# Performance work log

Hardware: AMD Instinct MI355X
Metric: run time of the kernel (lower is better)

The kernel has to match this reference:

```python
import math
import jax
import jax.numpy as jnp
from jax import lax
import numpy as np

D_MODEL = 1024
BATCH = 2
SEQ = 8192
DEPTH = 4

GRID_W = 64
CTX_LEN = 256
N_MOD = 9
N_NORMS = 6
D_FF = 2816
MACARON_W = 0.5
NORM_EPS = 1e-6
NEG_INF = -1e30

HY_CH = 256
HY_ORDER = 2
HY_EMB = 33
HY_FILT = 64
HY_SHORT = 3
HY_TARGET = 1e-2
HY_FAST = 0.3
HY_SLOW = 1.5

RW_HEADS = 6
RW_HD = 64
RW_W = RW_HEADS * RW_HD
RW_DECAY_LORA = 64
RW_AAA_LORA = 64
RW_GATE_LORA = 128
RW_GN_EPS = 64e-5
ROPE_BASE = 10000.0

NA_HEADS = 6
NA_HD = 64
NA_W = NA_HEADS * NA_HD
WIN_ROWS = 8
WIN_COLS = 16
COL_BLOCK = 16
COL_BAND = 32

MIX_W = HY_CH + RW_W + NA_W
HY_IN = (HY_ORDER + 1) * HY_CH
RW_IN = 3 * RW_W + 2 * RW_DECAY_LORA + 2 * RW_AAA_LORA + RW_GATE_LORA
NA_IN = 3 * NA_W
IN_W = HY_IN + RW_IN + NA_IN


def rmsnorm(x, g):
    xf = x.astype(jnp.float32)
    y = xf * lax.rsqrt(jnp.mean(xf * xf, axis=-1, keepdims=True) + NORM_EPS)
    return (y * g.astype(jnp.float32)).astype(x.dtype)


def modulate(x, shift, scale):
    return x * (1 + scale) + shift


def swiglu(u, w_gu, w_dn):
    gate, up = jnp.split(u @ w_gu, 2, axis=-1)
    return (jax.nn.silu(gate) * up) @ w_dn


def ffn_sublayer(h, shift, scale, gate, g_pre, g_post, w_gu, w_dn):
    u = modulate(rmsnorm(h, g_pre), shift, scale)
    return h + MACARON_W * gate * rmsnorm(swiglu(u, w_gu, w_dn), g_post)


def centred_depthwise_conv(x, w, b):
    k = w.shape[0]
    half = k // 2
    L = x.shape[1]
    xp = jnp.pad(x, ((0, 0), (half, half), (0, 0)))
    return sum(xp[:, j:j + L] * w[j] for j in range(k)) + b


def neighbour_tokens(x):
    xp = jnp.pad(x, ((0, 0), (1, 1), (0, 0)))
    return xp[:, :-2], xp[:, 2:]


def axial_rope_tables(L, hd):
    nf = hd // 4
    t = jnp.arange(L)
    row = (t // GRID_W).astype(jnp.float32)
    col = (t % GRID_W).astype(jnp.float32)
    inv = ROPE_BASE ** (-jnp.arange(nf, dtype=jnp.float32) / nf)
    ang_r = row[:, None] * inv
    ang_c = col[:, None] * inv
    ang = jnp.concatenate([ang_r, ang_r, ang_c, ang_c], axis=-1)
    return jnp.cos(ang), jnp.sin(ang)


def apply_rope(x, cos, sin):
    sh = x.shape
    L, hd = cos.shape
    xa = x.reshape(sh[:-1] + (2, 2, hd // 4))
    rot = jnp.stack([-xa[..., 1, :], xa[..., 0, :]], axis=-2).reshape(sh)
    bshape = (1, L) + (1,) * (x.ndim - 3) + (hd,)
    return (x * cos.reshape(bshape) + rot * sin.reshape(bshape)).astype(x.dtype)


def hyena_filters(L, w1, b1, w2, b2, w3, freq):
    f32 = jnp.float32
    t = jnp.linspace(0.0, 1.0, L, dtype=f32)[:, None]
    bands = (HY_EMB - 1) // 2
    ang = 2.0 * math.pi * jnp.arange(L, dtype=f32)[:, None] / L
    fr = jnp.linspace(1e-4, bands - 1, bands, dtype=f32)[None, :]
    z = jnp.concatenate([t, jnp.cos(fr * ang), -jnp.sin(fr * ang)], axis=-1)
    fq = freq.astype(f32)
    h = jnp.sin(fq * (z @ w1.astype(f32) + b1.astype(f32)))
    h = jnp.sin(fq * (h @ w2.astype(f32) + b2.astype(f32)))
    h = (h @ w3.astype(f32)).reshape(L, HY_ORDER, 2, HY_CH)
    deltas = jnp.abs(jnp.linspace(math.log(HY_TARGET) / HY_SLOW, math.log(HY_TARGET) / HY_FAST, HY_CH, dtype=f32))
    return h * jnp.exp(-t * deltas)[:, None, None, :]


def bidir_long_conv(u, h_fwd, h_bwd, bias):
    L = u.shape[1]
    n = 2 * L
    k = jnp.concatenate([h_fwd, jnp.zeros_like(h_fwd[:1]), h_bwd[:0:-1]], axis=0)
    uf = u.astype(jnp.float32)
    y = jnp.fft.irfft(jnp.fft.rfft(uf, n=n, axis=1) * jnp.fft.rfft(k, n=n, axis=0)[None], n=n, axis=1)[:, :L]
    return (y + uf * bias.astype(jnp.float32)).astype(u.dtype)


def hyena_mixer(p, conv_w, conv_b, filters, bias):
    v, *gates = jnp.split(centred_depthwise_conv(p, conv_w, conv_b), HY_ORDER + 1, axis=-1)
    z = v
    for o, gate in enumerate(gates):
        z = gate * bidir_long_conv(z, filters[:, o, 0], filters[:, o, 1], bias[o])
    return z


def l2_normalize(x):
    xf = x.astype(jnp.float32)
    n = jnp.sqrt(jnp.sum(xf * xf, axis=-1, keepdims=True))
    return (xf / jnp.maximum(n, 1e-12)).astype(x.dtype)


def rwkv_inputs(p, mu, w0, w2, a0, a2, g2, k_k, k_a, rope_cs):
    B, L, _ = p.shape
    prev, nxt = neighbour_tokens(p)
    xs = p + mu[0] * (prev - p) + mu[1] * (nxt - p)
    i1 = 3 * RW_W + 2 * RW_DECAY_LORA
    r, k, v, wd, ad, gd = jnp.split(xs, [RW_W, 2 * RW_W, 3 * RW_W, i1, i1 + 2 * RW_AAA_LORA], axis=-1)
    heads = lambda t: t.reshape(t.shape[:-1] + (RW_HEADS, RW_HD))
    g = jax.nn.sigmoid(gd) @ g2
    wd = jnp.tanh(wd.reshape(B, L, 2, RW_DECAY_LORA))
    logw = -jax.nn.softplus(-(w0 + jnp.einsum('bldr,drc->bldc', wd, w2))) - 0.5
    decay = jnp.exp(-jnp.exp(logw.astype(jnp.float32)))
    a = jax.nn.sigmoid(a0 + jnp.einsum('bldr,drc->bldc', ad.reshape(B, L, 2, RW_AAA_LORA), a2))
    kk = l2_normalize(heads(k * k_k))
    k_dir = heads(k[:, :, None] * (1 + (a - 1) * k_a))
    b = kk[:, :, None] * heads(a)
    r, v = heads(r), heads(v)
    r_s, kk_s, k_s, b_s = r, kk, k_dir, b
    if rope_cs is not None:
        r_s, kk_s, k_s, b_s = (apply_rope(t, rope_cs[0], rope_cs[1]) for t in (r, kk, k_dir, b))
    return (r_s, heads(decay), k_s, v, -kk_s, b_s), (r, k_dir, v, g)


def wkv7_scan(state0, scan_in, d, reverse, emit):
    r, decay, k, v, a, b = scan_in
    seq = tuple(jnp.moveaxis(t.astype(jnp.float32), 1, 0) for t in (r, decay[:, :, d], k[:, :, d], v, a, b[:, :, d]))

    def step(S, inp):
        r_t, w_t, k_t, v_t, a_t, b_t = inp
        sa = jnp.einsum('bhij,bhj->bhi', S, a_t)
        S = S * w_t[:, :, None, :] + sa[..., None] * b_t[:, :, None, :] + v_t[..., None] * k_t[:, :, None, :]
        return S, (jnp.einsum('bhij,bhj->bhi', S, r_t) if emit else None)

    S, ys = lax.scan(step, state0, seq, reverse=reverse)
    return S, (jnp.moveaxis(ys, 0, 1) if emit else None)


def rwkv_output(y_f, y_b, out_in, r_k, ln_w, ln_b):
    r, k_dir, v, g = out_in
    B, L = y_f.shape[:2]
    y = y_f + y_b
    mean = jnp.mean(y, axis=-1, keepdims=True)
    var = jnp.mean(jnp.square(y - mean), axis=-1, keepdims=True)
    y = ((y - mean) * lax.rsqrt(var + RW_GN_EPS)).reshape(B, L, RW_W) * ln_w + ln_b
    bonus = jnp.sum(r[:, :, None] * k_dir * r_k, axis=(2, 4))[..., None] * v
    return (y.astype(g.dtype) + bonus.reshape(B, L, RW_W)) * g


def natten_column_tables():
    ncb = GRID_W // COL_BLOCK
    qcols = np.arange(GRID_W).reshape(ncb, COL_BLOCK)
    win0 = np.clip(qcols - WIN_COLS // 2, 0, GRID_W - WIN_COLS)
    band0 = np.clip(np.arange(ncb) * COL_BLOCK - WIN_COLS // 2, 0, GRID_W - COL_BAND)
    band_cols = band0[:, None] + np.arange(COL_BAND)
    kc = band_cols[:, None, :]
    valid = (kc >= win0[..., None]) & (kc < win0[..., None] + WIN_COLS)
    col_off = np.clip(kc - qcols[..., None] + WIN_COLS - 1, 0, 2 * WIN_COLS - 2)
    return band_cols, valid, col_off


def natten_latent(q, k, v, k_ctx, v_ctx, rpb):
    B, L = q.shape[:2]
    rows = L // GRID_W
    kr = min(WIN_ROWS, rows)
    ncb = GRID_W // COL_BLOCK
    band_cols, valid, col_off = natten_column_tables()
    valid = jnp.asarray(valid)
    grid = lambda t: t.reshape(B, rows, GRID_W, NA_HEADS, NA_HD)
    qg, kg, vg = grid(q), grid(k), grid(v)
    scale = NA_HD ** -0.5
    n_loc = kr * COL_BAND

    def row_block(i):
        start = jnp.clip(i - WIN_ROWS // 2, 0, rows - kr)
        q_i = lax.dynamic_index_in_dim(qg, i, axis=1, keepdims=False).reshape(B, ncb, COL_BLOCK, NA_HEADS, NA_HD)
        k_i = jnp.take(lax.dynamic_slice_in_dim(kg, start, kr, axis=1), band_cols, axis=2)
        v_i = jnp.take(lax.dynamic_slice_in_dim(vg, start, kr, axis=1), band_cols, axis=2)
        row_off = start + jnp.arange(kr) - i + WIN_ROWS - 1
        bias = jnp.transpose(rpb[:, row_off][:, :, col_off], (0, 2, 3, 1, 4))
        s_loc = jnp.einsum('bnqhd,brnkhd->bhnqrk', q_i, k_i).astype(jnp.float32) * scale + bias.astype(jnp.float32)
        s_loc = jnp.where(valid[:, :, None, :], s_loc, NEG_INF)
        s_ctx = jnp.einsum('bnqhd,bchd->bhnqc', q_i, k_ctx).astype(jnp.float32) * scale
        s = jnp.concatenate([s_loc.reshape(B, NA_HEADS, ncb, COL_BLOCK, n_loc), s_ctx], axis=-1)
        p = jax.nn.softmax(s, axis=-1).astype(v.dtype)
        p_loc = p[..., :n_loc].reshape(B, NA_HEADS, ncb, COL_BLOCK, kr, COL_BAND)
        o = jnp.einsum('bhnqrk,brnkhd->bnqhd', p_loc, v_i) + jnp.einsum('bhnqc,bchd->bnqhd', p[..., n_loc:], v_ctx)
        return o.reshape(B, GRID_W, NA_W)

    out = lax.map(row_block, jnp.arange(rows))
    return jnp.moveaxis(out, 0, 1).reshape(B, L, NA_W)


def context_attention(q, k, v):
    B, Lc = q.shape[:2]
    s = jnp.einsum('bqhd,bkhd->bhqk', q, k).astype(jnp.float32) * NA_HD ** -0.5
    p = jax.nn.softmax(s, axis=-1).astype(v.dtype)
    return jnp.einsum('bhqk,bkhd->bqhd', p, v).reshape(B, Lc, NA_W)


# ... rest of the reference not shown
```

## Files before the change

kernel.hip:

```cpp
#include <hip/hip_runtime.h>
#include <hip/hip_cooperative_groups.h>
#include <cstdio>
namespace cg = cooperative_groups;
__device__ __forceinline__ int otid() { int t = threadIdx.x; asm volatile("" : "+v"(t)); return t; }
namespace pg8 {
#define PG8_LAS __attribute__((address_space(3)))
typedef unsigned short bf16_t;
typedef short bf16x8 __attribute__((ext_vector_type(8)));
typedef float f32x4 __attribute__((ext_vector_type(4)));
typedef unsigned u32x4 __attribute__((ext_vector_type(4)));
constexpr int BM = 256, BK = 64, HALF = 128, HTB = HALF * BK * 2  , STAGE_BYTES = 8 * HTB, NXCD = 8, WGM = 8;

__host__ __device__ __forceinline__ int lds_byte(int r, int c) { const int st = (r >> 4) * 2 + (c >> 5), rr = r & 15, cc = c & 31, ob = rr * 64 + cc * 2; return st * 1024 + (ob ^ (((ob >> 9) & 1) << 5)); }
__host__ __device__ __forceinline__ void stage_rc(int b, int& R, int& C) { const int st = b / 1024, sb = b % 1024, swz = sb ^ (((sb >> 9) & 1) << 5); R = (st >> 1) * 16 + swz / 64; C = (st & 1) * 32 + (swz % 64) / 2; }
__host__ __device__ __forceinline__ int perm32(int rho) { const int n = rho >> 4, i = rho & 15; return 8 * (i >> 2) + 4 * n + (i & 3); }

struct Unit { int pm, pn; };
struct Gemm { const bf16_t* A; const bf16_t* Bt; int M, N, K; };
struct StaticOrder {
    int nM, nN, nwg, G, c;
    __host__ __device__ void init(int M, int N, int G_, int c_) { nM = M / BM; nN = N / BM; nwg = nM * nN; G = G_; c = c_; }
    __host__ __device__ bool next(int i, Unit& u) const {
        const long L = (long)i * G + c; if (L >= nwg) return false;
        int wgid = (int)L; { const int q = nwg / NXCD, r = nwg % NXCD, xcd = wgid % NXCD, off = wgid / NXCD; wgid = (xcd < r ? xcd * (q + 1) : r * (q + 1) + (xcd - r) * q) + off; }
        const int nig = WGM * nN, gid = wgid / nig, fm = gid * WGM, gsz = (nM - fm) < WGM ? (nM - fm) : WGM;
        u.pm = fm + ((wgid % nig) % gsz); u.pn = (wgid % nig) / gsz; return true;
    }
    __device__ __forceinline__ void a_ready(const Unit&) const {}
    __device__ __forceinline__ void done(const Unit&) const {}
};
__device__ __forceinline__ unsigned cvt_pk_bf16(float lo, float hi) { unsigned r; asm volatile("v_cvt_pk_bf16_f32 %0, %1, %2" : "=v"(r) : "v"(lo), "v"(hi)); return r; }
template <class Epi, class Sched>
__device__ __forceinline__ void gemm_phase(PG8_LAS unsigned char* lds, const Gemm g, const Sched& S, const Epi& E) {
    const int tid = otid(), wid = __builtin_amdgcn_readfirstlane(tid >> 6), lane = tid & 63, wr = wid >> 2, wc = wid & 3, fr = lane & 15, fq = lane >> 4;
    const int K = g.K, nt = K / BK;
#define PG8_STAMP() do {} while (0)
    unsigned voffA[2], voffB[2];
#pragma unroll
    for (int i = 0; i < 2; ++i) { int R, C; stage_rc(tid * 16 + i * 8192, R, C); const int Rb = Epi::PERM ? ((R & ~31) + perm32(R & 31)) : R;
        voffA[i] = (unsigned)(R * K + C) * 2u; voffB[i] = (unsigned)(Rb * K + C) * 2u; }
    const size_t kstep = (size_t)(BK * 2);
    const size_t hstep = (size_t)HALF * K * 2;
    const size_t tstep = 2 * hstep;
    const unsigned ldsw = (unsigned)wid * 1024u;
    const int aoff = lds_byte(wr * 64 + fr, fq * 8), boff = lds_byte(wc * 32 + fr, fq * 8);
#define PG8_SA(b, h) (((b) * 2 + (h)) * HTB)
#define PG8_SB(b, h) ((4 + (b) * 2 + (h)) * HTB)
#define PG8_STAGE(bufoff, gbase, voff) do { _Pragma("unroll") for (int _i = 0; _i < 2; ++_i) \
        __builtin_amdgcn_global_load_lds((const unsigned*)((const char*)(gbase) + (voff)[_i]), (PG8_LAS unsigned*)(lds + (bufoff) + ldsw + _i * 8192), 16, 0, 0); } while (0)
#define PG8_LDA(dst, b, h) do { _Pragma("unroll") for (int m = 0; m < 4; ++m) _Pragma("unroll") for (int k = 0; k < 2; ++k) dst[m][k] = *(const PG8_LAS bf16x8*)(lds + PG8_SA(b, h) + aoff + m * 2048 + k * 1024); } while (0)
#define PG8_LDB(dst, b, h) do { _Pragma("unroll") for (int n = 0; n < 2; ++n) _Pragma("unroll") for (int k = 0; k < 2; ++k) dst[n][k] = *(const PG8_LAS bf16x8*)(lds + PG8_SB(b, h) + boff + n * 2048 + k * 1024); } while (0)
#define PG8_MMA(ai, bj, At, Bt) do { __builtin_amdgcn_s_setprio(1); _Pragma("unroll") for (int m = 0; m < 4; ++m) _Pragma("unroll") for (int n = 0; n < 2; ++n) _Pragma("unroll") for (int k = 0; k < 2; ++k) \
        acc[ai][bj][m][n] = __builtin_amdgcn_mfma_f32_16x16x32_bf16(Bt[n][k], At[m][k], acc[ai][bj][m][n], 0, 0, 0); __builtin_amdgcn_s_setprio(0); } while (0)
#define PG8_WAIT_V(n) asm volatile("s_waitcnt vmcnt(" #n ")" ::: "memory")
#define PG8_WAIT_L(n) asm volatile("s_waitcnt lgkmcnt(" #n ")" ::: "memory")
#define PG8_BAR __builtin_amdgcn_s_barrier()
#define PG8_SCHED __builtin_amdgcn_sched_barrier(0)
    Unit cur, nxt; int ui = 0;
    if (!S.next(0, cur)) return;
    f32x4 acc[2][2][4][2];
#pragma unroll
    for (int a = 0; a < 2; ++a)
#pragma unroll
        for (int b = 0; b < 2; ++b)
#pragma unroll
            for (int m = 0; m < 4; ++m)
#pragma unroll
                for (int n = 0; n < 2; ++n) acc[a][b][m][n] = (f32x4){0.f, 0.f, 0.f, 0.f};
    bf16x8 At[4][2], B0[2][2], B1[2][2];
    const char* cA = (const char*)g.A + (size_t)cur.pm * tstep; const char* cB = (const char*)g.Bt + (size_t)cur.pn * tstep;
    S.a_ready(cur);
    PG8_STAGE(PG8_SB(0, 0), cB, voffB); PG8_STAGE(PG8_SA(0, 0), cA, voffA); PG8_STAGE(PG8_SB(0, 1), cB + hstep, voffB); PG8_STAGE(PG8_SA(0, 1), cA + hstep, voffA);
    if (wr == 1) PG8_BAR;
    PG8_WAIT_V(4); PG8_BAR;
    PG8_STAGE(PG8_SB(1, 0), cB + kstep, voffB); PG8_STAGE(PG8_SA(1, 0), cA + kstep, voffA); PG8_STAGE(PG8_SB(1, 1), cB + hstep + kstep, voffB);
    PG8_WAIT_V(6); PG8_BAR;
    PG8_STAMP();
    for (;;) {
        const bool has_next = S.next(ui + 1, nxt);
        const char* nA = has_next ? (const char*)g.A + (size_t)nxt.pm * tstep : cA; const char* nB = has_next ? (const char*)g.Bt + (size_t)nxt.pn * tstep : cB;
        for (int t = 0; t < nt; t += 2) {
            const bool last = (t == nt - 2);
            const char* a1 = cA + (size_t)(t + 1) * kstep;
            const char* a2 = last ? nA : cA + (size_t)(t + 2) * kstep; const char* b2 = last ? nB : cB + (size_t)(t + 2) * kstep;
            const char* a3 = a2 + kstep; const char* b3 = b2 + kstep;
            if (last && has_next) S.a_ready(nxt);
            PG8_LDB(B0, 0, 0); PG8_SCHED; PG8_LDA(At, 0, 0); PG8_STAGE(PG8_SA(1, 1), a1 + hstep, voffA);
            PG8_WAIT_L(8); PG8_BAR; PG8_WAIT_L(0); PG8_MMA(0, 0, At, B0); PG8_BAR; PG8_SCHED;
            PG8_LDB(B1, 0, 1); PG8_STAGE(PG8_SB(0, 0), b2, voffB);
            PG8_BAR; PG8_WAIT_L(0); PG8_MMA(0, 1, At, B1); PG8_BAR;
            PG8_LDA(At, 0, 1); PG8_STAGE(PG8_SA(0, 0), a2, voffA);
            PG8_BAR; PG8_WAIT_L(0); PG8_MMA(1, 0, At, B0); PG8_BAR; PG8_SCHED;
            PG8_STAGE(PG8_SB(0, 1), b2 + hstep, voffB);
            PG8_WAIT_V(6); PG8_BAR; PG8_MMA(1, 1, At, B1); PG8_BAR;
            PG8_LDB(B0, 1, 0); PG8_SCHED; PG8_LDA(At, 1, 0); PG8_STAGE(PG8_SA(0, 1), a2 + hstep, voffA);
            PG8_WAIT_L(8); PG8_BAR; PG8_WAIT_L(0); PG8_MMA(0, 0, At, B0); PG8_BAR; PG8_SCHED;
            PG8_LDB(B1, 1, 1); PG8_STAGE(PG8_SB(1, 0), b3, voffB);
            PG8_BAR; PG8_WAIT_L(0); PG8_MMA(0, 1, At, B1); PG8_BAR;
            PG8_LDA(At, 1, 1); PG8_STAGE(PG8_SA(1, 0), a3, voffA);
            PG8_BAR; PG8_WAIT_L(0); PG8_MMA(1, 0, At, B0); PG8_BAR; PG8_SCHED;
            PG8_STAGE(PG8_SB(1, 1), b3 + hstep, voffB);
            PG8_WAIT_V(6); PG8_BAR; PG8_MMA(1, 1, At, B1); PG8_BAR;
        }
        PG8_STAMP();
        if constexpr (!Epi::AFTER_DRAIN) { E(acc, cur, wr, wc, fr, fq); S.done(cur); }
        PG8_STAMP();
        if (!has_next) break;
#pragma unroll
        for (int a = 0; a < 2; ++a)
#pragma unroll
            for (int b = 0; b < 2; ++b)
#pragma unroll
                for (int m = 0; m < 4; ++m)
#pragma unroll
                    for (int n = 0; n < 2; ++n) acc[a][b][m][n] = (f32x4){0.f, 0.f, 0.f, 0.f};
        cur = nxt; cA = nA; cB = nB; ++ui;
    }
    PG8_WAIT_V(0);
    if (wr == 0) PG8_BAR;
    PG8_BAR;
    if constexpr (Epi::AFTER_DRAIN) { E.fused(acc, cur, wr, wc, fr, fq, lds, wid, lane); S.done(cur); }
    PG8_STAMP();
#undef PG8_STAMP
#undef PG8_SA
#undef PG8_SB
#undef PG8_STAGE
#undef PG8_LDA
#undef PG8_LDB
#undef PG8_MMA
#undef PG8_WAIT_V
#undef PG8_WAIT_L
#undef PG8_BAR
#undef PG8_SCHED
}
}
#define LAS __attribute__((address_space(3)))
#define XB_TMO      128
#define XB_XCNT(j)  (256  + 64 * (j))
#define XB_XSUB(j)  (1280 + 64 * (j))
#define XB_XGEN(j)  (2304 + 64 * (j))
#define XB_TOP      3328
#define XB_TOPGEN   3392
#define XCD_BAR_WORDS 3456
#define XB_SPIN_CAP (1u << 18)

__device__ __forceinline__ unsigned xb_ld(unsigned* p)              { return __hip_atomic_load(p, __ATOMIC_RELAXED, __HIP_MEMORY_SCOPE_AGENT); }
__device__ __forceinline__ unsigned xb_add(unsigned* p, unsigned v) { return __hip_atomic_fetch_add(p, v, __ATOMIC_RELAXED, __HIP_MEMORY_SCOPE_AGENT); }
__device__ __forceinline__ unsigned xb_xcc_id() { return (unsigned)__builtin_amdgcn_s_getreg((3 << 11) | 20) & 0xFu; }
#define XB_SPIN(cond, bar) do { unsigned _sp = 0; while (cond) { __builtin_amdgcn_s_sleep(1); \
// ... 77 lines not shown
constexpr size_t WS_WLORA = WS_WOUT + (size_t)D * D * 2;
constexpr size_t WS_H = WS_WLORA + (size_t)2048 * 384 * 2;
constexpr size_t WS_U = WS_H + (size_t)T * D * 4;
constexpr size_t WS_S = WS_U + (size_t)T * D * 2;
constexpr size_t WS_Y = WS_S;
constexpr size_t WS_ACT = WS_Y + (size_t)T * D * 4;
constexpr size_t WS_FFN_END = WS_ACT + (size_t)T * DFF * 2;
constexpr size_t WS_PHY = WS_S;
constexpr size_t WS_PRW = WS_PHY + (size_t)T * HY_IN * 2;
constexpr size_t WS_YDIR = WS_PRW;
constexpr size_t WS_PNA = WS_PRW + (size_t)T * RW_IN * 2;
constexpr size_t WS_ALORA = WS_PNA + (size_t)T * NA_IN * 2;
constexpr size_t WS_DECAY = WS_ALORA + (size_t)T * 384 * 2;
constexpr size_t WS_LORAO = WS_DECAY + (size_t)2 * T * 384 * 4;
constexpr size_t WS_E = WS_LORAO;
constexpr size_t WS_ZP = WS_E + (size_t)24 * SEQ * 64 * 2;
constexpr size_t WS_GATE = WS_LORAO + (size_t)T * 1536 * 2;
static_assert(WS_ZP + (size_t)24 * 33 * 2 * 4096 * 4 <= WS_GATE, "E + ZP must fit in the LORAO region");
constexpr size_t WS_RS = WS_GATE + (size_t)T * 384 * 2;
constexpr size_t WS_KKS = WS_RS + (size_t)T * 384 * 2;
constexpr size_t WS_VS = WS_KKS + (size_t)T * 384 * 2;
constexpr size_t WS_KS = WS_VS + (size_t)T * 384 * 2;
constexpr size_t WS_BS = WS_KS + (size_t)2 * T * 384 * 2;
constexpr size_t WS_BONUS = WS_BS + (size_t)2 * T * 384 * 2;
constexpr size_t WS_FILT = al256(WS_BONUS + (size_t)T * 6 * 4);
constexpr size_t WS_FILTC = WS_FILT + (size_t)1024 * SEQ * 2;
constexpr size_t WS_SPEC = WS_FILTC + (size_t)1024 * CTX * 2;
constexpr size_t WS_Z1 = WS_SPEC + (size_t)512 * NFFT * 8;
constexpr size_t WS_VTL = WS_Z1 + (size_t)HYC * NB * SEQ * 4;
constexpr size_t WS_VTC = WS_VTL + (size_t)NB * 6 * 64 * SEQ * 2;
constexpr size_t WS_MIX_END = WS_VTC + (size_t)NB * 6 * 64 * CTX * 2;
constexpr size_t WS_BAR = al256(WS_MIX_END > WS_FFN_END ? WS_MIX_END : WS_FFN_END);
constexpr size_t WS_ROPE = al256(WS_BAR + (size_t)XCD_BAR_WORDS * 4);
constexpr size_t WS_END = WS_ROPE + (size_t)128 * 16 * 8;
static_assert(WS_END <= (size_t)4 * DEPTH * D * NMOD * 4, "workspace map exceeds 4x the largest input tensor");

struct Params { const float* in[34]; float* out; unsigned char* ws; };
enum { I_X = 0, I_C, I_CTX, I_CCTX, I_MODW, I_MODB, I_NORMG, I_F1GU, I_F1DN, I_F2GU, I_F2DN, I_WIN, I_WOUT, I_HCW, I_HCB, I_HW1, I_HB1, I_HW2, I_HB2, I_HW3, I_HFREQ, I_HBIAS,
       I_MU, I_W0, I_W2, I_A0, I_A2, I_G2, I_KK, I_KA, I_RK, I_LNW, I_LNB, I_RPB };

typedef LAS float* ldsfp;
__device__ __forceinline__ ldsfp vlds(const void* p) { ldsfp q = (ldsfp)p; asm volatile("" : "+v"(q)); return q; }
__device__ __forceinline__ float bf2f(bf16_t b) { return __uint_as_float(((unsigned)b) << 16); }
__device__ __forceinline__ bf16_t f2bf(float f) { unsigned u = __float_as_uint(f); u += 0x7FFFu + ((u >> 16) & 1u); return (bf16_t)(u >> 16); }
__device__ __forceinline__ float lo_bf(unsigned w) { return __uint_as_float(w << 16); }
__device__ __forceinline__ float hi_bf(unsigned w) { return __uint_as_float(w & 0xffff0000u); }
__device__ __forceinline__ float wsum(float v) {
#pragma unroll
    for (int o = 32; o > 0; o >>= 1) v += __shfl_xor(v, o);
    return v;
}
__device__ __forceinline__ float sigmoidf_(float x) { return __builtin_amdgcn_rcpf(1.0f + __expf(-x)); }
__device__ __forceinline__ void unpack8(const u32x4 w, float (&f)[8]) {
    f[0] = lo_bf(w.x); f[1] = hi_bf(w.x); f[2] = lo_bf(w.y); f[3] = hi_bf(w.y); f[4] = lo_bf(w.z); f[5] = hi_bf(w.z); f[6] = lo_bf(w.w); f[7] = hi_bf(w.w);
}
__device__ __forceinline__ void row_nbrs(int row, bool& hasp, bool& hasn) {
    if (row < TL) { const int t = row & (SEQ - 1); hasp = t > 0; hasn = t < SEQ - 1; }
    else { const int t = (row - TL) & (CTX - 1); hasp = t > 0; hasn = t < CTX - 1; }
}

__device__ __forceinline__ void ph_modv(const Params& P, float* lds) {
    const int tid = otid();
    float* sv = lds;
    float* red = lds + 3072;
    for (int i = tid; i < 3072; i += NTHR) { const int s = i >> 10, k = i & 1023; const float c = s < 2 ? P.in[I_C][s * 1024 + k] : P.in[I_CCTX][k]; sv[i] = c / (1.0f + expf(-c)); }
    __syncthreads();
// ... 77 lines not shown
              for (int e = 0; e < 33; ++e) a += __shfl(z, e) * w1[e * 64 + lane];
              const float h1 = sinf(fq * a);
              float c = bb2;
#pragma unroll
              for (int i = 0; i < 64; ++i) c += __shfl(h1, i) * w2f[i * 64 + lane];
              hl[lane * 32 + p] = sinf(fq * c); }
          __syncthreads();
          float acc0[32], acc1[32];
#pragma unroll
          for (int p = 0; p < 32; ++p) { acc0[p] = 0.f; acc1[p] = 0.f; }
#pragma unroll 2
          for (int i = 0; i < 64; ++i) { const float wa = w3[(size_t)i * 1024 + tid], wb = w3[(size_t)i * 1024 + 512 + tid];
#pragma unroll
              for (int p4 = 0; p4 < 8; ++p4) { const f32x4 hv = *(const LAS f32x4*)(hl + i * 32 + p4 * 4);
                  acc0[p4 * 4 + 0] += hv.x * wa; acc0[p4 * 4 + 1] += hv.y * wa; acc0[p4 * 4 + 2] += hv.z * wa; acc0[p4 * 4 + 3] += hv.w * wa;
                  acc1[p4 * 4 + 0] += hv.x * wb; acc1[p4 * 4 + 1] += hv.y * wb; acc1[p4 * 4 + 2] += hv.z * wb; acc1[p4 * 4 + 3] += hv.w * wb; } }
          const float dl = hy_delta(tid & 255), sc = task < 256 ? (1.0f / NFFT) : 1.0f, invL = 1.0f / (float)(L - 1);
          bf16_t* dst = task < 256 ? (bf16_t*)(ws + WS_FILT) + (size_t)tid * SEQ + n0 : (bf16_t*)(ws + WS_FILTC) + (size_t)tid * CTX + n0;
          const size_t cstep = task < 256 ? (size_t)512 * SEQ : (size_t)512 * CTX;
#pragma unroll
          for (int p8 = 0; p8 < 4; ++p8) { float d[8];
#pragma unroll
              for (int k = 0; k < 8; ++k) d[k] = __expf(-((float)(n0 + p8 * 8 + k) * invL) * dl) * sc;
              u32x4 w; w.x = cvt_pk_bf16(acc0[p8 * 8 + 0] * d[0], acc0[p8 * 8 + 1] * d[1]); w.y = cvt_pk_bf16(acc0[p8 * 8 + 2] * d[2], acc0[p8 * 8 + 3] * d[3]);
              w.z = cvt_pk_bf16(acc0[p8 * 8 + 4] * d[4], acc0[p8 * 8 + 5] * d[5]); w.w = cvt_pk_bf16(acc0[p8 * 8 + 6] * d[6], acc0[p8 * 8 + 7] * d[7]);
              *(u32x4*)(dst + p8 * 8) = w;
              w.x = cvt_pk_bf16(acc1[p8 * 8 + 0] * d[0], acc1[p8 * 8 + 1] * d[1]); w.y = cvt_pk_bf16(acc1[p8 * 8 + 2] * d[2], acc1[p8 * 8 + 3] * d[3]);
              w.z = cvt_pk_bf16(acc1[p8 * 8 + 4] * d[4], acc1[p8 * 8 + 5] * d[5]); w.w = cvt_pk_bf16(acc1[p8 * 8 + 6] * d[6], acc1[p8 * 8 + 7] * d[7]);
              *(u32x4*)(dst + cstep + p8 * 8) = w; }
      }
      __syncthreads(); }
}

__device__ __forceinline__ void ph_rowpass(const Params& P, int mode, int lpost, int gate_i, int gpost_i, float ps, int lpre, int gpre_i, int shift_i, int scale_i) {
    const int tid = otid(), lane = tid & 63, gw = blockIdx.x * NWAVE + (tid >> 6), nw = gridDim.x * NWAVE;
    const float* modv = (const float*)(P.ws + WS_MODV);
    float* H = (float*)(P.ws + WS_H); const bf16_t* Y = (const bf16_t*)(P.ws + WS_Y); bf16_t* U = (bf16_t*)(P.ws + WS_U);
    int cur_s = -1;
    float4 A[4], Bv[4], Cv[4];
#pragma unroll
    for (int j = 0; j < 4; ++j) { A[j] = make_float4(0.f, 0.f, 0.f, 0.f); Bv[j] = A[j]; Cv[j] = A[j]; }
    for (int row = gw; row < T; row += nw) {
        const int s = row < SEQ ? 0 : (row < TL ? 1 : 2);
        if (s != cur_s) { cur_s = s;
#pragma unroll
            for (int j = 0; j < 4; ++j) { const int e = lane * 4 + 256 * j;
                if (mode != 0) { const float4 g = *(const float4*)(modv + ((size_t)lpost * 3 + s) * NMOD + gate_i * D + e); const float4 gp = *(const float4*)(P.in[I_NORMG] + ((size_t)lpost * 6 + gpost_i) * D + e);
                    A[j] = make_float4(ps * g.x * gp.x, ps * g.y * gp.y, ps * g.z * gp.z, ps * g.w * gp.w); }
                if (mode != 2) { const float4 sc = *(const float4*)(modv + ((size_t)lpre * 3 + s) * NMOD + scale_i * D + e); const float4 gq = *(const float4*)(P.in[I_NORMG] + ((size_t)lpre * 6 + gpre_i) * D + e);
                    Bv[j] = make_float4(gq.x * (1.f + sc.x), gq.y * (1.f + sc.y), gq.z * (1.f + sc.z), gq.w * (1.f + sc.w));
                    Cv[j] = *(const float4*)(modv + ((size_t)lpre * 3 + s) * NMOD + shift_i * D + e); } } }
        float4 h[4];
        if (mode == 0) { const float* src = row < TL ? P.in[I_X] + (size_t)row * D : P.in[I_CTX] + (size_t)(row - TL) * D;
#pragma unroll
            for (int j = 0; j < 4; ++j) h[j] = *(const float4*)(src + lane * 4 + 256 * j);
        } else {
            float4 y[4]; float ss = 0.f;
#pragma unroll
            for (int j = 0; j < 4; ++j) { h[j] = *(const float4*)(H + (size_t)row * D + lane * 4 + 256 * j); { const u32x2 yw = *(const u32x2*)(Y + (size_t)row * D + lane * 4 + 256 * j); y[j] = make_float4(lo_bf(yw.x), hi_bf(yw.x), lo_bf(yw.y), hi_bf(yw.y)); }
                ss += y[j].x * y[j].x + y[j].y * y[j].y + y[j].z * y[j].z + y[j].w * y[j].w; }
            ss = wsum(ss); const float r = rsqrtf(ss * (1.0f / D) + NORM_EPS);
#pragma unroll
            for (int j = 0; j < 4; ++j) { h[j].x += A[j].x * (y[j].x * r); h[j].y += A[j].y * (y[j].y * r); h[j].z += A[j].z * (y[j].z * r); h[j].w += A[j].w * (y[j].w * r); }
        }
        if (mode == 2) { if (row < TL) {
#pragma unroll
                for (int j = 0; j < 4; ++j) *(float4*)(P.out + (size_t)row * D + lane * 4 + 256 * j) = h[j]; }
            continue; }
        float s2 = 0.f;
#pragma unroll
        for (int j = 0; j < 4; ++j) { *(float4*)(H + (size_t)row * D + lane * 4 + 256 * j) = h[j]; s2 += h[j].x * h[j].x + h[j].y * h[j].y + h[j].z * h[j].z + h[j].w * h[j].w; }
        s2 = wsum(s2); const float r2 = rsqrtf(s2 * (1.0f / D) + NORM_EPS);
#pragma unroll
        for (int j = 0; j < 4; ++j) { u32x2 w; w.x = cvt_pk_bf16(h[j].x * r2 * Bv[j].x + Cv[j].x, h[j].y * r2 * Bv[j].y + Cv[j].y); w.y = cvt_pk_bf16(h[j].z * r2 * Bv[j].z + Cv[j].z, h[j].w * r2 * Bv[j].w + Cv[j].w);
            *(u32x2*)(U + (size_t)row * D + lane * 4 + 256 * j) = w; }
    }
}

struct EpiGU {
    static constexpr bool PERM = true, AFTER_DRAIN = false;
    bf16_t* O;
    __device__ __forceinline__ void operator()(const f32x4 (&acc)[2][2][4][2], const pg8::Unit& u, int wr, int wc, int fr, int fq) const {
        const int row0 = u.pm * 256 + wr * 64 + fr, col0 = u.pn * 128 + wc * 32 + 8 * fq;
#pragma unroll
        for (int ai = 0; ai < 2; ++ai)
#pragma unroll
            for (int m = 0; m < 4; ++m) { float o[8];
#pragma unroll
                for (int n = 0; n < 2; ++n)
#pragma unroll
                    for (int j = 0; j < 4; ++j) { const float g = acc[ai][0][m][n][j], up = acc[ai][1][m][n][j]; o[n * 4 + j] = g * __builtin_amdgcn_rcpf(1.0f + __expf(-g)) * up; }
                u32x4 w; w.x = cvt_pk_bf16(o[0], o[1]); w.y = cvt_pk_bf16(o[2], o[3]); w.z = cvt_pk_bf16(o[4], o[5]); w.w = cvt_pk_bf16(o[6], o[7]);
                *(u32x4*)(O + (size_t)(row0 + ai * 128 + m * 16) * DFF + col0) = w; }
    }
};
struct EpiF32 {
    static constexpr bool PERM = true, AFTER_DRAIN = false;
    bf16_t* C;
    __device__ __forceinline__ void operator()(const f32x4 (&acc)[2][2][4][2], const pg8::Unit& u, int wr, int wc, int fr, int fq) const {
        const int row0 = u.pm * 256 + wr * 64 + fr, col0 = u.pn * 256 + wc * 32 + 8 * fq;
#pragma unroll
        for (int ai = 0; ai < 2; ++ai)
#pragma unroll
            for (int m = 0; m < 4; ++m) { bf16_t* rowp = C + (size_t)(row0 + ai * 128 + m * 16) * D + col0;
#pragma unroll
                for (int bj = 0; bj < 2; ++bj) { const f32x4 v0 = acc[ai][bj][m][0], v1 = acc[ai][bj][m][1];
                    u32x4 w; w.x = cvt_pk_bf16(v0[0], v0[1]); w.y = cvt_pk_bf16(v0[2], v0[3]); w.z = cvt_pk_bf16(v1[0], v1[1]); w.w = cvt_pk_bf16(v1[2], v1[3]);
                    *(u32x4*)(rowp + bj * 128) = w; } }
    }
};
struct EpiWin {
    static constexpr bool PERM = true, AFTER_DRAIN = false;
    bf16_t* PHYT; bf16_t* PRW; bf16_t* PNA;
    __device__ __forceinline__ void operator()(const f32x4 (&acc)[2][2][4][2], const pg8::Unit& u, int wr, int wc, int fr, int fq) const {
        const int row0 = u.pm * 256 + wr * 64 + fr;
        if (u.pn < 3) {
#pragma unroll
            for (int bj = 0; bj < 2; ++bj) { bf16_t* cp = PHYT + (size_t)(u.pn * 256 + bj * 128 + wc * 32 + 8 * fq) * T + row0;
#pragma unroll
                for (int ai = 0; ai < 2; ++ai)
#pragma unroll
                    for (int m = 0; m < 4; ++m) { const f32x4 v0 = acc[ai][bj][m][0], v1 = acc[ai][bj][m][1]; bf16_t* rp = cp + ai * 128 + m * 16;
                        const unsigned w0 = cvt_pk_bf16(v0[0], v0[1]), w1 = cvt_pk_bf16(v0[2], v0[3]), w2 = cvt_pk_bf16(v1[0], v1[1]), w3 = cvt_pk_bf16(v1[2], v1[3]);
                        rp[0] = (bf16_t)w0; rp[(size_t)T] = (bf16_t)(w0 >> 16); rp[(size_t)2 * T] = (bf16_t)w1; rp[(size_t)3 * T] = (bf16_t)(w1 >> 16);
                        rp[(size_t)4 * T] = (bf16_t)w2; rp[(size_t)5 * T] = (bf16_t)(w2 >> 16); rp[(size_t)6 * T] = (bf16_t)w3; rp[(size_t)7 * T] = (bf16_t)(w3 >> 16); } }
            return; }
        bf16_t* base; int ld, cbase;
        if (u.pn < 9) { base = PRW; ld = RW_IN; cbase = u.pn * 256 - HY_IN; }
        else { base = PNA; ld = NA_IN; cbase = u.pn * 256 - HY_IN - RW_IN; }
        const int nbj = (u.pn == 13) ? 1 : 2;
#pragma unroll
        for (int ai = 0; ai < 2; ++ai)
#pragma unroll
            for (int m = 0; m < 4; ++m)
#pragma unroll
                for (int bj = 0; bj < 2; ++bj) { if (bj < nbj) { const f32x4 v0 = acc[ai][bj][m][0], v1 = acc[ai][bj][m][1];
                    u32x4 w; w.x = cvt_pk_bf16(v0[0], v0[1]); w.y = cvt_pk_bf16(v0[2], v0[3]); w.z = cvt_pk_bf16(v1[0], v1[1]); w.w = cvt_pk_bf16(v1[2], v1[3]);
                    *(u32x4*)(base + (size_t)(row0 + ai * 128 + m * 16) * ld + cbase + bj * 128 + wc * 32 + 8 * fq) = w; } }
    }
};
struct EpiLora {
    static constexpr bool PERM = true, AFTER_DRAIN = false;
    bf16_t* LO; bf16_t* GATE;
// ... 539 lines not shown

typedef const __attribute__((address_space(4))) Params* KParamsPtr;
__device__ __forceinline__ const Params* fresh_params() { KParamsPtr q = (KParamsPtr)__builtin_amdgcn_kernarg_segment_ptr(); asm volatile("" : "+s"(q)); return (const Params*)q; }
__global__ void __launch_bounds__(NTHR, 2) fwd_megakernel(Params P_unused, int ph_lo, int ph_hi) {
    extern __shared__ __attribute__((aligned(16))) unsigned char smem[];
    cg::grid_group grid = cg::this_grid();
    LAS unsigned char* lds3 = (LAS unsigned char*)smem;
    float* ldsf = (float*)smem; float2* X = (float2*)smem; float* ex = (float*)(smem + LDS_MAIN);
    { volatile LAS unsigned* st = (volatile LAS unsigned*)(lds3 + LDS_MAIN + 4096); if (threadIdx.x == 0) { st[0] = 0u; st[1] = 0u; } }
    __syncthreads();
    XcdBarrier xbar = xcd_barrier_post((unsigned*)(((const Params*)fresh_params())->ws + WS_BAR), (volatile LAS unsigned*)(lds3 + LDS_MAIN + 4096));
    int ph = 0;
#ifndef REP_GEMM
#define REP_GEMM 1
#endif
#ifndef REP_SCAN
#define REP_SCAN 1
#endif
#ifndef REP_MISC
#define REP_MISC 1
#endif
#ifndef REP_HY
#define REP_HY 1
#endif
#define PHASE_BEGIN if (ph >= ph_lo && ph < ph_hi) { const Params& P = *fresh_params(); unsigned char* ws = P.ws; (void)ws;
#ifndef REP_SYNC
#define REP_SYNC 1
#endif
#define PHASE_END   if (ph + 1 < ph_hi) { for (int rs_ = 0; rs_ < REP_SYNC; ++rs_) { if (ph == 0) grid.sync(); else xcd_barrier(xbar); } } } ++ph;
    PHASE_BEGIN ph_modv(P, ldsf); PHASE_END
    for (int l = 0; l < DEPTH; ++l) {
        PHASE_BEGIN
            for (int rep_ = 0; rep_ < REP_MISC; ++rep_) ph_prep(P, l, ldsf);
            if (l == 0) ph_rowpass(P, 0, 0, 0, 0, 0.f, 0, 0, 0, 1);
            else ph_rowpass(P, 1, l - 1, 8, 5, 0.5f, l, 0, 0, 1);
        PHASE_END
        PHASE_BEGIN { EpiGU E{(bf16_t*)(ws + WS_ACT)}; for (int rep_ = 0; rep_ < REP_GEMM; ++rep_) run_gemm(lds3, (const bf16_t*)(ws + WS_U), (const bf16_t*)(ws + WS_WGU1), T, 2 * DFF, D, E); } PHASE_END
        PHASE_BEGIN { EpiF32 E{(bf16_t*)(ws + WS_Y)}; for (int rep_ = 0; rep_ < REP_GEMM; ++rep_) run_gemm(lds3, (const bf16_t*)(ws + WS_ACT), (const bf16_t*)(ws + WS_WDN1), T, D, DFF, E); } PHASE_END
        PHASE_BEGIN ph_rowpass(P, 1, l, 2, 1, 0.5f, l, 2, 3, 4); PHASE_END
        PHASE_BEGIN { EpiWin E{(bf16_t*)(ws + WS_PHY), (bf16_t*)(ws + WS_PRW), (bf16_t*)(ws + WS_PNA)}; for (int rep_ = 0; rep_ < REP_GEMM; ++rep_) run_gemm(lds3, (const bf16_t*)(ws + WS_U), (const bf16_t*)(ws + WS_WIN), T, INWP, D, E); } PHASE_END
        PHASE_BEGIN
            for (int rep_ = 0; rep_ < REP_MISC; ++rep_) { ph_loraprep(P, l);
            for (int it = blockIdx.x; it < NB * 128 * 6 + NB * 4 * 6; it += gridDim.x) vt_tile(P, it, (unsigned short*)smem); }
            for (int rep_ = 0; rep_ < REP_HY; ++rep_) for (int it = blockIdx.x; it < 512; it += gridDim.x) hy_spec_task(P, l, it >> 8, it & 255, X, ex);
        PHASE_END
        PHASE_BEGIN { EpiLora E{(bf16_t*)(ws + WS_LORAO), (bf16_t*)(ws + WS_GATE)};
            for (int rep_ = 0; rep_ < REP_GEMM; ++rep_) run_gemm(lds3, (const bf16_t*)(ws + WS_ALORA), (const bf16_t*)(ws + WS_WLORA), T, 2048, 384, E); } PHASE_END
        PHASE_BEGIN
            for (int rep_ = 0; rep_ < REP_MISC; ++rep_) ph_rwkvprep(P, l);
            for (int rep_ = 0; rep_ < REP_HY; ++rep_) for (int c = blockIdx.x; c < HYC; c += gridDim.x) hy_task1(P, l, c, X, ex);
        PHASE_END
        PHASE_BEGIN {
            const int wv = __builtin_amdgcn_readfirstlane(otid() >> 6);
            if (wv < 4) { const int k = wv * (int)gridDim.x + (int)blockIdx.x;
                if (k < 24 * NSEG) { const int chain = k / NSEG, g = k % NSEG; float* ring = ldsf + wv * (SCH * 320);
                    for (int rep_ = 0; rep_ < REP_SCAN; ++rep_) { if (g == 0) scan_seg<false>(P, chain, g, ring); else scan_seg<true>(P, chain, g, ring); } } }
            else for (int it = (wv - 4) * (int)gridDim.x + (int)blockIdx.x; it < NAT_TASKS; it += 4 * (int)gridDim.x) natten_task(P, l, it);
        } PHASE_END
        PHASE_BEGIN
            if (blockIdx.x < 24) scan_combine(P, blockIdx.x, ldsf);
            else for (int rep_ = 0; rep_ < REP_HY; ++rep_) for (int c = blockIdx.x - 24; c < HYC; c += gridDim.x - 24) hy_task2(P, l, c, X);
        PHASE_END
        PHASE_BEGIN for (int rep_ = 0; rep_ < REP_MISC; ++rep_) ph_rwkvout(P, l, ldsf); PHASE_END
        PHASE_BEGIN { EpiF32 E{(bf16_t*)(ws + WS_Y)}; for (int rep_ = 0; rep_ < REP_GEMM; ++rep_) run_gemm(lds3, (const bf16_t*)(ws + WS_U), (const bf16_t*)(ws + WS_WOUT), T, D, D, E); } PHASE_END
        PHASE_BEGIN ph_rowpass(P, 1, l, 5, 3, 1.0f, l, 4, 6, 7); PHASE_END
        PHASE_BEGIN { EpiGU E{(bf16_t*)(ws + WS_ACT)}; for (int rep_ = 0; rep_ < REP_GEMM; ++rep_) run_gemm(lds3, (const bf16_t*)(ws + WS_U), (const bf16_t*)(ws + WS_WGU2), T, 2 * DFF, D, E); } PHASE_END
        PHASE_BEGIN { EpiF32 E{(bf16_t*)(ws + WS_Y)}; for (int rep_ = 0; rep_ < REP_GEMM; ++rep_) run_gemm(lds3, (const bf16_t*)(ws + WS_ACT), (const bf16_t*)(ws + WS_WDN2), T, D, DFF, E); } PHASE_END
    }
    PHASE_BEGIN ph_rowpass(P, 2, DEPTH - 1, 8, 5, 0.5f, 0, 0, 0, 0); PHASE_END
#undef PHASE_BEGIN
#undef PHASE_END
}
constexpr int N_PHASES = 1 + DEPTH * 15 + 1;

extern "C" void kernel_launch(void* const* d_in, const int* in_sizes, int n_in, void* d_out, int out_size, void* d_ws, size_t ws_size, hipStream_t stream) {
    static int grid = 0;
    if (grid == 0) {
        if (n_in != 34 || ws_size < WS_END) { fprintf(stderr, "kernel_launch: need 34 inputs and %zu bytes of workspace; got %d, %zu\n", (size_t)WS_END, n_in, ws_size); grid = -1; return; }
        int dev = 0, cus = 0, per_cu = 0;
        hipGetDevice(&dev); hipDeviceGetAttribute(&cus, hipDeviceAttributeMultiprocessorCount, dev);
        if (hipFuncSetAttribute((const void*)fwd_megakernel, hipFuncAttributeMaxDynamicSharedMemorySize, LDS_BYTES) != hipSuccess) { fprintf(stderr, "kernel_launch: hipFuncSetAttribute failed\n"); grid = -1; return; }
        if (hipOccupancyMaxActiveBlocksPerMultiprocessor(&per_cu, (const void*)fwd_megakernel, NTHR, LDS_BYTES) != hipSuccess || per_cu < 1) { fprintf(stderr, "kernel_launch: occupancy query says %d\n", per_cu); per_cu = 1; }
        (void)hipGetLastError();
        grid = cus;
    }
    if (grid < 0) return;
    if (hipMemsetAsync((char*)d_ws + WS_BAR, 0, (size_t)XCD_BAR_WORDS * 4, stream) != hipSuccess) { fprintf(stderr, "kernel_launch: memset of the barrier words failed\n"); return; }
    Params p{};
    for (int i = 0; i < 34; ++i) p.in[i] = (const float*)d_in[i];
    p.out = (float*)d_out; p.ws = (unsigned char*)d_ws;
#if MK_SPLIT
    for (int ph = 0; ph < N_PHASES; ++ph) { int lo = ph, hi = ph + 1; hipLaunchKernelGGL(fwd_megakernel, dim3(grid), dim3(NTHR), LDS_BYTES, stream, p, lo, hi); }
#else
    int lo = 0, hi = N_PHASES;
    void* args[] = {&p, &lo, &hi};
    hipError_t e = hipLaunchCooperativeKernel((const void*)fwd_megakernel, dim3(grid), dim3(NTHR), args, LDS_BYTES, stream);
    if (e != hipSuccess) fprintf(stderr, "cooperative launch failed: %s (grid %d)\n", hipGetErrorString(e), grid);
#endif
}
```

Measured before the change: 8.296 ms.

## Split-K the context-row tail tiles of the N=1024 GEMMs to balance load

The three output-projection GEMMs (down-proj 1, mixer out-proj, down-proj 2) now use a TailOrder scheduler. The 256 latent-row tiles run as before, while the 8 context-row tiles are split along K into chunks of 4 k-tiles. Each chunk writes fp32 partials to a new YC workspace region, and the following rowpass sums them before the norm. This spreads the leftover tail tiles over idle workgroups so fewer CUs sit waiting at the phase barrier. The cost is extra fp32 partial writes and reads, and the REP_GEMM repetition loop is dropped for these phases. zero_yc is defined but never called.

```diff
diff --git a/kernel.hip b/kernel.hip
--- a/kernel.hip
+++ b/kernel.hip
@@ -15,7 +15,7 @@
 __host__ __device__ __forceinline__ void stage_rc(int b, int& R, int& C) { const int st = b / 1024, sb = b % 1024, swz = sb ^ (((sb >> 9) & 1) << 5); R = (st >> 1) * 16 + swz / 64; C = (st & 1) * 32 + (swz % 64) / 2; }
 __host__ __device__ __forceinline__ int perm32(int rho) { const int n = rho >> 4, i = rho & 15; return 8 * (i >> 2) + 4 * n + (i & 3); }
 
-struct Unit { int pm, pn; };
+struct Unit { int pm, pn, kt0, nkt; };
 struct Gemm { const bf16_t* A; const bf16_t* Bt; int M, N, K; };
 struct StaticOrder {
     int nM, nN, nwg, G, c;
@@ -24,7 +24,7 @@
         const long L = (long)i * G + c; if (L >= nwg) return false;
         int wgid = (int)L; { const int q = nwg / NXCD, r = nwg % NXCD, xcd = wgid % NXCD, off = wgid / NXCD; wgid = (xcd < r ? xcd * (q + 1) : r * (q + 1) + (xcd - r) * q) + off; }
         const int nig = WGM * nN, gid = wgid / nig, fm = gid * WGM, gsz = (nM - fm) < WGM ? (nM - fm) : WGM;
-        u.pm = fm + ((wgid % nig) % gsz); u.pn = (wgid % nig) / gsz; return true;
+        u.pm = fm + ((wgid % nig) % gsz); u.pn = (wgid % nig) / gsz; u.kt0 = 0; u.nkt = 0; return true;
     }
     __device__ __forceinline__ void a_ready(const Unit&) const {}
     __device__ __forceinline__ void done(const Unit&) const {}
@@ -68,7 +68,8 @@
 #pragma unroll
                 for (int n = 0; n < 2; ++n) acc[a][b][m][n] = (f32x4){0.f, 0.f, 0.f, 0.f};
     bf16x8 At[4][2], B0[2][2], B1[2][2];
-    const char* cA = (const char*)g.A + (size_t)cur.pm * tstep; const char* cB = (const char*)g.Bt + (size_t)cur.pn * tstep;
+    const char* cA = (const char*)g.A + (size_t)cur.pm * tstep + (size_t)cur.kt0 * kstep; const char* cB = (const char*)g.Bt + (size_t)cur.pn * tstep + (size_t)cur.kt0 * kstep;
+    int ntc = cur.nkt > 0 ? cur.nkt : nt;
     S.a_ready(cur);
     PG8_STAGE(PG8_SB(0, 0), cB, voffB); PG8_STAGE(PG8_SA(0, 0), cA, voffA); PG8_STAGE(PG8_SB(0, 1), cB + hstep, voffB); PG8_STAGE(PG8_SA(0, 1), cA + hstep, voffA);
     if (wr == 1) PG8_BAR;
@@ -78,9 +79,9 @@
     PG8_STAMP();
     for (;;) {
         const bool has_next = S.next(ui + 1, nxt);
-        const char* nA = has_next ? (const char*)g.A + (size_t)nxt.pm * tstep : cA; const char* nB = has_next ? (const char*)g.Bt + (size_t)nxt.pn * tstep : cB;
-        for (int t = 0; t < nt; t += 2) {
-            const bool last = (t == nt - 2);
+        const char* nA = has_next ? (const char*)g.A + (size_t)nxt.pm * tstep + (size_t)nxt.kt0 * kstep : cA; const char* nB = has_next ? (const char*)g.Bt + (size_t)nxt.pn * tstep + (size_t)nxt.kt0 * kstep : cB;
+        for (int t = 0; t < ntc; t += 2) {
+            const bool last = (t == ntc - 2);
             const char* a1 = cA + (size_t)(t + 1) * kstep;
             const char* a2 = last ? nA : cA + (size_t)(t + 2) * kstep; const char* b2 = last ? nB : cB + (size_t)(t + 2) * kstep;
             const char* a3 = a2 + kstep; const char* b3 = b2 + kstep;
@@ -114,7 +115,7 @@
                 for (int m = 0; m < 4; ++m)
 #pragma unroll
                     for (int n = 0; n < 2; ++n) acc[a][b][m][n] = (f32x4){0.f, 0.f, 0.f, 0.f};
-        cur = nxt; cA = nA; cB = nB; ++ui;
+        cur = nxt; cA = nA; cB = nB; ++ui; ntc = cur.nkt > 0 ? cur.nkt : nt;
     }
     PG8_WAIT_V(0);
     if (wr == 0) PG8_BAR;
@@ -258,6 +259,8 @@
 constexpr size_t WS_MIX_END = WS_VTC + (size_t)NB * 6 * 64 * CTX * 2;
 constexpr size_t WS_BAR = al256(WS_MIX_END > WS_FFN_END ? WS_MIX_END : WS_FFN_END);
 constexpr size_t WS_ROPE = al256(WS_BAR + (size_t)XCD_BAR_WORDS * 4);
+constexpr size_t WS_YC = WS_FFN_END + (size_t)(8 << 20);
+static_assert(WS_YC + (size_t)11 * TC * D * 4 <= WS_FILT, "YC partials must stay below the filter tables");
 constexpr size_t WS_END = WS_ROPE + (size_t)128 * 16 * 8;
 static_assert(WS_END <= (size_t)4 * DEPTH * D * NMOD * 4, "workspace map exceeds 4x the largest input tensor");
 
@@ -401,7 +404,7 @@
       __syncthreads(); }
 }
 
-__device__ __forceinline__ void ph_rowpass(const Params& P, int mode, int lpost, int gate_i, int gpost_i, float ps, int lpre, int gpre_i, int shift_i, int scale_i) {
+__device__ __forceinline__ void ph_rowpass(const Params& P, int mode, int lpost, int gate_i, int gpost_i, float ps, int lpre, int gpre_i, int shift_i, int scale_i, int nsplit) {
     const int tid = otid(), lane = tid & 63, gw = blockIdx.x * NWAVE + (tid >> 6), nw = gridDim.x * NWAVE;
     const float* modv = (const float*)(P.ws + WS_MODV);
     float* H = (float*)(P.ws + WS_H); const bf16_t* Y = (const bf16_t*)(P.ws + WS_Y); bf16_t* U = (bf16_t*)(P.ws + WS_U);
@@ -426,7 +429,8 @@
         } else {
             float4 y[4]; float ss = 0.f;
 #pragma unroll
-            for (int j = 0; j < 4; ++j) { h[j] = *(const float4*)(H + (size_t)row * D + lane * 4 + 256 * j); { const u32x2 yw = *(const u32x2*)(Y + (size_t)row * D + lane * 4 + 256 * j); y[j] = make_float4(lo_bf(yw.x), hi_bf(yw.x), lo_bf(yw.y), hi_bf(yw.y)); }
+            for (int j = 0; j < 4; ++j) { h[j] = *(const float4*)(H + (size_t)row * D + lane * 4 + 256 * j); if (row < TL) { const u32x2 yw = *(const u32x2*)(Y + (size_t)row * D + lane * 4 + 256 * j); y[j] = make_float4(lo_bf(yw.x), hi_bf(yw.x), lo_bf(yw.y), hi_bf(yw.y)); } else { const float* yp = (const float*)(P.ws + WS_YC) + (size_t)(row - TL) * D + lane * 4 + 256 * j; float4 a = *(const float4*)yp;
+                    for (int q = 1; q < nsplit; ++q) { const float4 b4 = *(const float4*)(yp + (size_t)q * TC * D); a.x += b4.x; a.y += b4.y; a.z += b4.z; a.w += b4.w; } y[j] = a; }
                 ss += y[j].x * y[j].x + y[j].y * y[j].y + y[j].z * y[j].z + y[j].w * y[j].w; }
             ss = wsum(ss); const float r = rsqrtf(ss * (1.0f / D) + NORM_EPS);
 #pragma unroll
@@ -463,21 +467,53 @@
                 *(u32x4*)(O + (size_t)(row0 + ai * 128 + m * 16) * DFF + col0) = w; }
     }
 };
+
+struct TailOrder {
+    int nsplit, kp, G, c;
+    __device__ void init(int K, int KP, int G_, int c_) { kp = KP; nsplit = (K / 64) / KP; G = G_; c = c_; }
+    __device__ bool next(int i, pg8::Unit& u) const {
+        const long L = (long)i * G + c;
+        if (L < 256) { int wgid = (int)L; { const int q = 256 / 8, xcd = wgid % 8, off = wgid / 8; wgid = xcd * q + off; }
+            const int nig = 8 * 4, gid = wgid / nig, fm = gid * 8; u.pm = fm + ((wgid % nig) % 8); u.pn = (wgid % nig) / 8; u.kt0 = 0; u.nkt = 0; return true; }
+        const int L2 = (int)(L - 256); if (L2 >= 8 * nsplit) return false;
+        const int tile = L2 / nsplit, ks = L2 % nsplit; u.pm = 64 + (tile >> 2); u.pn = tile & 3; u.kt0 = ks * kp; u.nkt = kp; return true;
+    }
+    __device__ __forceinline__ void a_ready(const pg8::Unit&) const {}
+    __device__ __forceinline__ void done(const pg8::Unit&) const {}
+};
 struct EpiF32 {
     static constexpr bool PERM = true, AFTER_DRAIN = false;
-    bf16_t* C;
+    bf16_t* C; float* YC;
     __device__ __forceinline__ void operator()(const f32x4 (&acc)[2][2][4][2], const pg8::Unit& u, int wr, int wc, int fr, int fq) const {
         const int row0 = u.pm * 256 + wr * 64 + fr, col0 = u.pn * 256 + wc * 32 + 8 * fq;
-#pragma unroll
-        for (int ai = 0; ai < 2; ++ai)
-#pragma unroll
-            for (int m = 0; m < 4; ++m) { bf16_t* rowp = C + (size_t)(row0 + ai * 128 + m * 16) * D + col0;
-#pragma unroll
-                for (int bj = 0; bj < 2; ++bj) { const f32x4 v0 = acc[ai][bj][m][0], v1 = acc[ai][bj][m][1];
-                    u32x4 w; w.x = cvt_pk_bf16(v0[0], v0[1]); w.y = cvt_pk_bf16(v0[2], v0[3]); w.z = cvt_pk_bf16(v1[0], v1[1]); w.w = cvt_pk_bf16(v1[2], v1[3]);
-                    *(u32x4*)(rowp + bj * 128) = w; } }
+        if (u.pm < 64) {
+#pragma unroll
+            for (int ai = 0; ai < 2; ++ai)
+#pragma unroll
+                for (int m = 0; m < 4; ++m) { bf16_t* rowp = C + (size_t)(row0 + ai * 128 + m * 16) * D + col0;
+#pragma unroll
+                    for (int bj = 0; bj < 2; ++bj) { const f32x4 v0 = acc[ai][bj][m][0], v1 = acc[ai][bj][m][1];
+                        u32x4 w; w.x = cvt_pk_bf16(v0[0], v0[1]); w.y = cvt_pk_bf16(v0[2], v0[3]); w.z = cvt_pk_bf16(v1[0], v1[1]); w.w = cvt_pk_bf16(v1[2], v1[3]);
+                        *(u32x4*)(rowp + bj * 128) = w; } }
+        } else { float* base = YC + (size_t)(u.kt0 >> 2) * TC * D;
+#pragma unroll
+            for (int ai = 0; ai < 2; ++ai)
+#pragma unroll
+                for (int m = 0; m < 4; ++m) { float* rowp = base + (size_t)(row0 - TL + ai * 128 + m * 16) * D + col0;
+#pragma unroll
+                    for (int bj = 0; bj < 2; ++bj)
+#pragma unroll
+                        for (int n = 0; n < 2; ++n) *(f32x4*)(rowp + bj * 128 + n * 4) = acc[ai][bj][m][n]; }
+        }
     }
 };
+template <class Epi> __device__ __forceinline__ void run_gemm_tail(LAS unsigned char* lds, const bf16_t* A, const bf16_t* Bt, int K, const Epi& E) {
+    asm volatile("" : "+s"(K));
+    pg8::Gemm g{A, Bt, T, D, K}; TailOrder S; S.init(K, 4, (int)gridDim.x, (int)blockIdx.x);
+    pg8::gemm_phase<Epi, TailOrder>(lds, g, S, E);
+    __syncthreads();
+}
+__device__ __forceinline__ void zero_yc(const Params& P) { float4* z = (float4*)(P.ws + WS_YC); for (int i = blockIdx.x * NTHR + otid(); i < TC * D / 4; i += gridDim.x * NTHR) z[i] = make_float4(0.f, 0.f, 0.f, 0.f); }
 struct EpiWin {
     static constexpr bool PERM = true, AFTER_DRAIN = false;
     bf16_t* PHYT; bf16_t* PRW; bf16_t* PNA;
@@ -1083,12 +1119,12 @@
     for (int l = 0; l < DEPTH; ++l) {
         PHASE_BEGIN
             for (int rep_ = 0; rep_ < REP_MISC; ++rep_) ph_prep(P, l, ldsf);
-            if (l == 0) ph_rowpass(P, 0, 0, 0, 0, 0.f, 0, 0, 0, 1);
-            else ph_rowpass(P, 1, l - 1, 8, 5, 0.5f, l, 0, 0, 1);
+            if (l == 0) ph_rowpass(P, 0, 0, 0, 0, 0.f, 0, 0, 0, 1, 1);
+            else ph_rowpass(P, 1, l - 1, 8, 5, 0.5f, l, 0, 0, 1, 11);
         PHASE_END
         PHASE_BEGIN { EpiGU E{(bf16_t*)(ws + WS_ACT)}; for (int rep_ = 0; rep_ < REP_GEMM; ++rep_) run_gemm(lds3, (const bf16_t*)(ws + WS_U), (const bf16_t*)(ws + WS_WGU1), T, 2 * DFF, D, E); } PHASE_END
-        PHASE_BEGIN { EpiF32 E{(bf16_t*)(ws + WS_Y)}; for (int rep_ = 0; rep_ < REP_GEMM; ++rep_) run_gemm(lds3, (const bf16_t*)(ws + WS_ACT), (const bf16_t*)(ws + WS_WDN1), T, D, DFF, E); } PHASE_END
-        PHASE_BEGIN ph_rowpass(P, 1, l, 2, 1, 0.5f, l, 2, 3, 4); PHASE_END
+        PHASE_BEGIN { EpiF32 E{(bf16_t*)(ws + WS_Y), (float*)(ws + WS_YC)}; run_gemm_tail(lds3, (const bf16_t*)(ws + WS_ACT), (const bf16_t*)(ws + WS_WDN1), DFF, E); } PHASE_END
+        PHASE_BEGIN ph_rowpass(P, 1, l, 2, 1, 0.5f, l, 2, 3, 4, 11); PHASE_END
         PHASE_BEGIN { EpiWin E{(bf16_t*)(ws + WS_PHY), (bf16_t*)(ws + WS_PRW), (bf16_t*)(ws + WS_PNA)}; for (int rep_ = 0; rep_ < REP_GEMM; ++rep_) run_gemm(lds3, (const bf16_t*)(ws + WS_U), (const bf16_t*)(ws + WS_WIN), T, INWP, D, E); } PHASE_END
         PHASE_BEGIN
             for (int rep_ = 0; rep_ < REP_MISC; ++rep_) { ph_loraprep(P, l);
@@ -1113,12 +1149,12 @@
             else for (int rep_ = 0; rep_ < REP_HY; ++rep_) for (int c = blockIdx.x - 24; c < HYC; c += gridDim.x - 24) hy_task2(P, l, c, X);
         PHASE_END
         PHASE_BEGIN for (int rep_ = 0; rep_ < REP_MISC; ++rep_) ph_rwkvout(P, l, ldsf); PHASE_END
-        PHASE_BEGIN { EpiF32 E{(bf16_t*)(ws + WS_Y)}; for (int rep_ = 0; rep_ < REP_GEMM; ++rep_) run_gemm(lds3, (const bf16_t*)(ws + WS_U), (const bf16_t*)(ws + WS_WOUT), T, D, D, E); } PHASE_END
-        PHASE_BEGIN ph_rowpass(P, 1, l, 5, 3, 1.0f, l, 4, 6, 7); PHASE_END
+        PHASE_BEGIN { EpiF32 E{(bf16_t*)(ws + WS_Y), (float*)(ws + WS_YC)}; run_gemm_tail(lds3, (const bf16_t*)(ws + WS_U), (const bf16_t*)(ws + WS_WOUT), D, E); } PHASE_END
+        PHASE_BEGIN ph_rowpass(P, 1, l, 5, 3, 1.0f, l, 4, 6, 7, 4); PHASE_END
         PHASE_BEGIN { EpiGU E{(bf16_t*)(ws + WS_ACT)}; for (int rep_ = 0; rep_ < REP_GEMM; ++rep_) run_gemm(lds3, (const bf16_t*)(ws + WS_U), (const bf16_t*)(ws + WS_WGU2), T, 2 * DFF, D, E); } PHASE_END
-        PHASE_BEGIN { EpiF32 E{(bf16_t*)(ws + WS_Y)}; for (int rep_ = 0; rep_ < REP_GEMM; ++rep_) run_gemm(lds3, (const bf16_t*)(ws + WS_ACT), (const bf16_t*)(ws + WS_WDN2), T, D, DFF, E); } PHASE_END
-    }
-    PHASE_BEGIN ph_rowpass(P, 2, DEPTH - 1, 8, 5, 0.5f, 0, 0, 0, 0); PHASE_END
+        PHASE_BEGIN { EpiF32 E{(bf16_t*)(ws + WS_Y), (float*)(ws + WS_YC)}; run_gemm_tail(lds3, (const bf16_t*)(ws + WS_ACT), (const bf16_t*)(ws + WS_WDN2), DFF, E); } PHASE_END
+    }
+    PHASE_BEGIN ph_rowpass(P, 2, DEPTH - 1, 8, 5, 0.5f, 0, 0, 0, 0, 11); PHASE_END
 #undef PHASE_BEGIN
 #undef PHASE_END
 }
```

Result: no change. 8.252 ms (-0.5%).
